# Performance work log

Hardware: AMD Instinct MI355X
Metric: run time of the kernel (lower is better)

The kernel has to match this reference:

```python
import jax
import jax.numpy as jnp
from jax import lax
import numpy as np

D_MODEL = 2048
BATCH = 8
SEQ = 2048
DEPTH = 2

N_A_LAYERS = DEPTH // 2
N_B_LAYERS = DEPTH - N_A_LAYERS

DEEPNORM_ALPHA = (2 * DEPTH) ** 0.25
DEEPNORM_BETA = (8 * DEPTH) ** -0.25
LN_EPS = 1e-5
MACARON_WEIGHT = 0.5

D_FF = ((8 * D_MODEL // 3 + 255) // 256) * 256

RET_HEADS = 8
RET_QK_DIM = D_MODEL // RET_HEADS
RET_V_DIM = 2 * D_MODEL // RET_HEADS
RET_CHUNK = 128
RET_ROPE_BASE = 10000.0

NSA_HEADS = 16
NSA_KV_GROUPS = 4
NSA_HEAD_DIM = D_MODEL // NSA_HEADS
NSA_HEADS_PER_GROUP = NSA_HEADS // NSA_KV_GROUPS
CMP_BLOCK = 32
CMP_STRIDE = 16
CMP_HIDDEN = 4 * NSA_HEAD_DIM
SLC_BLOCK = 64
SLC_TOP = 8
WINDOW = 512
NSA_QUERY_BLOCK = 64
FORCE_BONUS = 1e4

ROPE_THETA = 500000.0
ROPE_DIMS = NSA_HEAD_DIM // 4

NEG_INF = -1e30


def layer_norm(x, g, b):
    xf = x.astype(jnp.float32)
    mu = jnp.mean(xf, axis=-1, keepdims=True)
    var = jnp.mean(jnp.square(xf - mu), axis=-1, keepdims=True)
    return ((xf - mu) * lax.rsqrt(var + LN_EPS) * g.astype(jnp.float32) + b.astype(jnp.float32)).astype(x.dtype)


def swiglu(x, w_in, w_out):
    a, u = jnp.split(x @ w_in, 2, axis=-1)
    return (jax.nn.silu(a) * u) @ w_out


def rotary(x, pos, rot_dims, theta):
    half = rot_dims // 2
    inv_freq = jnp.power(jnp.float32(theta), -jnp.arange(half, dtype=jnp.float32) / half)
    ang = pos.astype(jnp.float32)[:, None] * inv_freq[None, :]
    cos, sin = jnp.cos(ang), jnp.sin(ang)
    xf = x.astype(jnp.float32)
    x1, x2 = xf[..., :half], xf[..., half:rot_dims]
    out = jnp.concatenate([x1 * cos - x2 * sin, x2 * cos + x1 * sin, xf[..., rot_dims:]], axis=-1)
    return out.astype(x.dtype)


def retention(x, w_in, gn_g, gn_b, w_out):
    bsz, t_len, _ = x.shape
    h, dk, dv = RET_HEADS, RET_QK_DIM, RET_V_DIM
    proj = x @ w_in
    q, k, v, g = jnp.split(proj, [h * dk, 2 * h * dk, 2 * h * dk + h * dv], axis=-1)
    heads = lambda t, d: t.reshape(bsz, t_len, h, d).transpose(0, 2, 1, 3)
    pos = jnp.arange(t_len)
    q = rotary(heads(q, dk), pos, dk, RET_ROPE_BASE).astype(jnp.float32)
    k = rotary(heads(k, dk), pos, dk, RET_ROPE_BASE).astype(jnp.float32) * (dk ** -0.5)
    v = heads(v, dv).astype(jnp.float32)

    log_gamma = jnp.log(1.0 - jnp.power(2.0, -5.0 - jnp.arange(h, dtype=jnp.float32)))
    c = RET_CHUNK
    n_chunks = t_len // c
    idx = jnp.arange(c, dtype=jnp.float32)
    diff = idx[:, None] - idx[None, :]
    decay_inner = jnp.where(diff >= 0, jnp.exp(log_gamma[:, None, None] * jnp.maximum(diff, 0.0)), 0.0)
    xi = jnp.exp(log_gamma[:, None] * (idx + 1.0))[..., None]
    zeta = jnp.exp(log_gamma[:, None] * (c - 1.0 - idx))[..., None]
    gamma_c = jnp.exp(log_gamma * c)[:, None, None]

    chunk = lambda t: t.reshape(bsz, h, n_chunks, c, t.shape[-1]).transpose(2, 0, 1, 3, 4)

    def step(state, inp):
        qi, ki, vi = inp
        s = jnp.einsum('bhnd,bhmd->bhnm', qi, ki) * decay_inner
        inner = jnp.einsum('bhnm,bhmv->bhnv', s, vi)
        cross = jnp.einsum('bhnd,bhdv->bhnv', qi, state) * xi
        new_state = jnp.einsum('bhmd,bhmv->bhdv', ki * zeta, vi) + gamma_c * state
        return new_state, inner + cross

    state0 = jnp.zeros((bsz, h, dk, dv), jnp.float32)
    _, out = lax.scan(step, state0, (chunk(q), chunk(k), chunk(v)))
    out = out.transpose(1, 0, 3, 2, 4).reshape(bsz, t_len, h, dv)
    mu = jnp.mean(out, axis=-1, keepdims=True)
    var = jnp.mean(jnp.square(out - mu), axis=-1, keepdims=True)
    gn = (out - mu) * lax.rsqrt(var + LN_EPS)
    gn = gn.reshape(bsz, t_len, h * dv) * gn_g.astype(jnp.float32) + gn_b.astype(jnp.float32)
    y = jax.nn.silu(g.astype(jnp.float32)) * gn
    return y.astype(x.dtype) @ w_out


def nsa_shared_kv(h, kv_w, cmp_pos, cmp_w1, cmp_b1, cmp_w2):
    bsz, t_len, _ = h.shape
    g, hd = NSA_KV_GROUPS, NSA_HEAD_DIM
    kv = (h @ kv_w).reshape(bsz, t_len, 6, g, hd).transpose(2, 0, 3, 1, 4)
    n_cmp = (t_len - CMP_BLOCK) // CMP_STRIDE + 1
    blk = jnp.arange(n_cmp)[:, None] * CMP_STRIDE + jnp.arange(CMP_BLOCK)[None, :]
    blocks = kv[0:2][:, :, :, blk, :] + cmp_pos[:, None, None, None]
    flat = blocks.reshape(2, bsz, g, n_cmp, CMP_BLOCK * hd)
    hid = jax.nn.gelu(jnp.einsum('cbgnf,cfe->cbgne', flat, cmp_w1) + cmp_b1[:, None, None, None])
    comp = jnp.einsum('cbgne,ced->cbgnd', hid, cmp_w2)
    pos = jnp.arange(t_len)
    cmp_end = jnp.arange(n_cmp) * CMP_STRIDE + CMP_BLOCK - 1
    k_cmp = rotary(comp[0], cmp_end, ROPE_DIMS, ROPE_THETA)
    v_cmp = comp[1]
    k_slc = rotary(kv[2], pos, ROPE_DIMS, ROPE_THETA)
    k_win = rotary(kv[4], pos, ROPE_DIMS, ROPE_THETA)
    return (k_cmp, v_cmp, k_slc, kv[3], k_win, kv[5])


def overlap_matrix(t_len):
    n_cmp = (t_len - CMP_BLOCK) // CMP_STRIDE + 1
    n_slc = t_len // SLC_BLOCK
    cs = np.arange(n_cmp)[:, None] * CMP_STRIDE
    ss = np.arange(n_slc)[None, :] * SLC_BLOCK
    return jnp.asarray(((cs < ss + SLC_BLOCK) & (cs + CMP_BLOCK > ss)).astype(np.float32))


def nsa_attention(x, kvs, w_in, w_out):
    k_cmp, v_cmp, k_slc, v_slc, k_win, v_win = kvs
    bsz, t_len, _ = x.shape
    h, g, hg, hd = NSA_HEADS, NSA_KV_GROUPS, NSA_HEADS_PER_GROUP, NSA_HEAD_DIM
    proj = x @ w_in
    q = proj[..., :h * hd].reshape(bsz, t_len, g, hg, hd).transpose(0, 2, 3, 1, 4)
    gates = jax.nn.sigmoid(proj[..., h * hd:].astype(jnp.float32)).reshape(bsz, t_len, g, hg, 3).transpose(0, 2, 3, 1, 4)
    pos = jnp.arange(t_len)
    q = rotary(q, pos, ROPE_DIMS, ROPE_THETA) * (hd ** -0.5)

    n_cmp = k_cmp.shape[2]
    cmp_end = jnp.arange(n_cmp) * CMP_STRIDE + CMP_BLOCK - 1
    cmp_mask = cmp_end[None, :] <= pos[:, None]
    has_cmp = jnp.any(cmp_mask, axis=-1).astype(jnp.float32)[:, None]
    s_cmp = jnp.einsum('bgitd,bgnd->bgitn', q, k_cmp).astype(jnp.float32)
    p_cmp = jax.nn.softmax(jnp.where(cmp_mask, s_cmp, NEG_INF), axis=-1) * has_cmp
    o_cmp = jnp.einsum('bgitn,bgnd->bgitd', p_cmp.astype(v_cmp.dtype), v_cmp)

    n_slc = t_len // SLC_BLOCK
    top = min(SLC_TOP, n_slc)
    p_slc = jnp.einsum('bgitn,nj->bgtj', p_cmp, overlap_matrix(t_len))
    blk_ids = jnp.arange(n_slc)
    cur = pos // SLC_BLOCK
    valid = (blk_ids * SLC_BLOCK)[None, :] <= pos[:, None]
    forced = (blk_ids[None, :] == 0) | (blk_ids[None, :] == cur[:, None]) | (blk_ids[None, :] == cur[:, None] - 1)
    score = jnp.where(valid, p_slc + jnp.where(forced, FORCE_BONUS, 0.0), -1.0)
    _, sel_idx = lax.top_k(score, top)

    k_slc_blk = k_slc.reshape(bsz, g, n_slc, SLC_BLOCK, hd)
    v_slc_blk = v_slc.reshape(bsz, g, n_slc, SLC_BLOCK, hd)
    pad = ((0, 0), (0, 0), (WINDOW, 0), (0, 0))
    k_win_pad = jnp.pad(k_win, pad)
    v_win_pad = jnp.pad(v_win, pad)
    qb_len = NSA_QUERY_BLOCK
    n_qb = t_len // qb_len
    gather = jax.vmap(jax.vmap(lambda kb, ib: kb[ib]))

    def block_fn(qb):
        s0 = qb * qb_len
        q_b = lax.dynamic_slice_in_dim(q, s0, qb_len, axis=3)
        t_b = s0 + jnp.arange(qb_len)
        idx_b = lax.dynamic_slice_in_dim(sel_idx, s0, qb_len, axis=2)
        kg = gather(k_slc_blk, idx_b).reshape(bsz, g, qb_len, top * SLC_BLOCK, hd)
        vg = gather(v_slc_blk, idx_b).reshape(bsz, g, qb_len, top * SLC_BLOCK, hd)
        tok = (idx_b[..., None] * SLC_BLOCK + jnp.arange(SLC_BLOCK)).reshape(bsz, g, qb_len, top * SLC_BLOCK)
        m_slc = tok <= t_b[:, None]
        s = jnp.einsum('bgiqd,bgqkd->bgiqk', q_b, kg).astype(jnp.float32)
        p = jax.nn.softmax(jnp.where(m_slc[:, :, None], s, NEG_INF), axis=-1)
        o_s = jnp.einsum('bgiqk,bgqkd->bgiqd', p.astype(vg.dtype), vg)
        kw = lax.dynamic_slice_in_dim(k_win_pad, s0, WINDOW + qb_len, axis=2)
        vw = lax.dynamic_slice_in_dim(v_win_pad, s0, WINDOW + qb_len, axis=2)
        kpos = s0 - WINDOW + jnp.arange(WINDOW + qb_len)
        m_win = (kpos[None, :] >= 0) & (kpos[None, :] <= t_b[:, None]) & (kpos[None, :] > t_b[:, None] - WINDOW)
        sw = jnp.einsum('bgiqd,bgkd->bgiqk', q_b, kw).astype(jnp.float32)
        pw = jax.nn.softmax(jnp.where(m_win, sw, NEG_INF), axis=-1)
        o_w = jnp.einsum('bgiqk,bgkd->bgiqd', pw.astype(vw.dtype), vw)
        return o_s, o_w

    o_slc, o_win = lax.map(block_fn, jnp.arange(n_qb))
    o_slc = jnp.moveaxis(o_slc, 0, 3).reshape(bsz, g, hg, t_len, hd)
    o_win = jnp.moveaxis(o_win, 0, 3).reshape(bsz, g, hg, t_len, hd)

    o = gates[..., 0:1] * o_cmp + gates[..., 1:2] * o_slc + gates[..., 2:3] * o_win
    o = o.astype(x.dtype).transpose(0, 3, 1, 2, 4).reshape(bsz, t_len, h * hd)
    return o @ w_out


def setup_inputs(seed: int = 0) -> dict:
    key = jax.random.key(seed)
    ks = jax.random.split(key, 24)
    f32 = jnp.float32

    def w(k, shape, fan_in, scale=1.0):
        return jax.random.normal(k, shape, f32) * (scale * fan_in ** -0.5)

    ret_cols = 2 * RET_HEADS * RET_QK_DIM + 2 * RET_HEADS * RET_V_DIM
    nsa_cols = NSA_HEADS * NSA_HEAD_DIM + 3 * NSA_HEADS
    return {
        "x": jax.random.normal(ks[0], (BATCH, SEQ, D_MODEL), f32),
        "ln_g": 1.0 + 0.02 * jax.random.normal(ks[1], (DEPTH, 3, D_MODEL), f32),
        "ln_b": 0.02 * jax.random.normal(ks[2], (DEPTH, 3, D_MODEL), f32),
        "ffn1_w_in": w(ks[3], (DEPTH, D_MODEL, 2 * D_FF), D_MODEL),
        "ffn1_w_out": w(ks[4], (DEPTH, D_FF, D_MODEL), D_FF, DEEPNORM_BETA),
        "ffn2_w_in": w(ks[5], (DEPTH, D_MODEL, 2 * D_FF), D_MODEL),
        "ffn2_w_out": w(ks[6], (DEPTH, D_FF, D_MODEL), D_FF, DEEPNORM_BETA),
        "ret_w_in": w(ks[7], (N_A_LAYERS, D_MODEL, ret_cols), D_MODEL),
        "ret_gn_g": 1.0 + 0.02 * jax.random.normal(ks[8], (N_A_LAYERS, RET_HEADS * RET_V_DIM), f32),
# ... rest of the reference not shown
```

## Files before the change

kernel.hip:

```cpp
#include <hip/hip_runtime.h>
#include <hip/hip_cooperative_groups.h>
#include <cstdint>
#include <cstdio>
namespace cg = cooperative_groups;

#define LAS __attribute__((address_space(3)))
typedef unsigned short bf16_t;
typedef short bf16x8 __attribute__((ext_vector_type(8)));
typedef short s16x4 __attribute__((ext_vector_type(4)));
typedef float f32x4 __attribute__((ext_vector_type(4)));
typedef float f32x16 __attribute__((ext_vector_type(16)));
typedef unsigned u32x4 __attribute__((ext_vector_type(4)));
typedef unsigned u32x2 __attribute__((ext_vector_type(2)));
typedef LAS unsigned char* ldsp;

constexpr int BATCH = 8, T = 2048, D = 2048, M = BATCH * T, FF = 5632;
constexpr int RETC = 12288;
constexpr int KVC = 3072, NQC = 2304;
constexpr float ALPHA = 1.41421356237f, LN_EPS = 1e-5f;
constexpr float QSCALE = 0.08838834764831845f * 1.4426950408889634f;
constexpr int RC = 64;

constexpr size_t MiB = 1u << 20;
constexpr size_t W_FFN1_IN = 0;
// ... 241 lines not shown
                for (int m = 0; m < 4; ++m)
#pragma unroll
                    for (int n = 0; n < 2; ++n) acc[a][b][m][n] = (f32x4){0.f, 0.f, 0.f, 0.f};
        cur = nxt; cA = nA; cB = nB; ++ui;
        if (wr == 1) PG8_BAR;
    }
    PG8_WAIT_V(0);
    PG8_BAR;
#undef PG8_SA
#undef PG8_SB
#undef PG8_STAGE
#undef PG8_LDA
#undef PG8_LDB
#undef PG8_MMA
#undef PG8_WAIT_V
#undef PG8_WAIT_L
#undef PG8_BAR
#undef PG8_SCHED
}
}

struct Params {
    const float* x; const float* ln_g; const float* ln_b;
    const float* ffn1_in; const float* ffn1_out; const float* ffn2_in; const float* ffn2_out;
    const float* ret_in; const float* gn_g; const float* gn_b; const float* ret_out;
    const float* kv_w; const float* cmp_pos; const float* cmp_w1; const float* cmp_b1; const float* cmp_w2;
    const float* nsa_q; const float* nsa_out;
    float* out; unsigned char* ws;
    int ph_lo, ph_hi;
};

__device__ __forceinline__ int dest_row(int n, int mode) { if (mode == 0) return n; const int isu = n >= FF ? 1 : 0, j = n - isu * FF; return (j >> 7) * 256 + isu * 128 + (j & 127); }
__device__ __forceinline__ void transpose_item(const float* W, int K, int N, bf16_t* WT, int mode, LAS float* scr, int item, int nblk, int lane) {
    const int kb = item / nblk, nb = item % nblk, k0 = 64 * kb, n0 = 32 * nb;
    const int nn = n0 + (lane & 31); const bool inb = nn < N;
#pragma unroll 8
    for (int i = 0; i < 32; ++i) { const int kk = 2 * i + (lane >> 5); scr[kk * 33 + (lane & 31)] = inb ? W[(size_t)(k0 + kk) * N + nn] : 0.f; }
    asm volatile("s_waitcnt lgkmcnt(0)" ::: "memory");
    const int c = lane & 7;
#pragma unroll
    for (int j = 0; j < 4; ++j) { const int n = (lane >> 3) + 8 * j; const LAS float* s = scr + (8 * c) * 33 + n;
        u32x4 o; o.x = pk2(s[0 * 33], s[1 * 33]); o.y = pk2(s[2 * 33], s[3 * 33]); o.z = pk2(s[4 * 33], s[5 * 33]); o.w = pk2(s[6 * 33], s[7 * 33]);
        *(u32x4*)(WT + (size_t)dest_row(n0 + n, mode) * K + k0 + 8 * c) = o; }
    asm volatile("s_waitcnt lgkmcnt(0)" ::: "memory");
}
__device__ __forceinline__ void convert_one(ldsp lds, const float* W, int K, int N, int Npad, int mode, bf16_t* WT) {
    const int tid = opaque_tid(), lane = tid & 63, wave = rfl(tid >> 6);
    LAS float* scr = (LAS float*)(lds + wave * 8448);
    const int gw = blockIdx.x * 8 + wave, NGW = gridDim.x * 8;
    const int nblk = Npad / 32, nitems = (K / 64) * nblk;
    for (int it = gw; it < nitems; it += NGW) transpose_item(W, K, N, WT, mode, scr, it, nblk, lane);
}

__device__ __forceinline__ void ln_phase(const float* Y, float* X, bf16_t* Xb, const float* g, const float* b) {
    const int tid = opaque_tid(), lane = tid & 63, wave = rfl(tid >> 6);
    const int gw = blockIdx.x * 8 + wave, NGW = gridDim.x * 8;
    f32x4 gv[8], bv[8];
#pragma unroll
    for (int j = 0; j < 8; ++j) { gv[j] = *(const f32x4*)(g + 4 * lane + 256 * j); bv[j] = *(const f32x4*)(b + 4 * lane + 256 * j); }
    for (int m = gw; m < M; m += NGW) {
        const f32x4* yr = (const f32x4*)(Y + (size_t)m * D) + lane; f32x4 v[8]; float s = 0.f;
#pragma unroll
        for (int j = 0; j < 8; ++j) { v[j] = yr[64 * j]; s += (v[j][0] + v[j][1]) + (v[j][2] + v[j][3]); }
        const float mean = wave_sum(s) * (1.f / D); float s2 = 0.f;
#pragma unroll
        for (int j = 0; j < 8; ++j) { v[j] = v[j] - mean; s2 += (v[j][0] * v[j][0] + v[j][1] * v[j][1]) + (v[j][2] * v[j][2] + v[j][3] * v[j][3]); }
        const float rstd = 1.f / sqrtf(wave_sum(s2) * (1.f / D) + LN_EPS);
        f32x4* xr = (f32x4*)(X + (size_t)m * D) + lane; u32x2* br = (u32x2*)(Xb + (size_t)m * D) + lane;
#pragma unroll
        for (int j = 0; j < 8; ++j) { const f32x4 o = v[j] * rstd * gv[j] + bv[j]; xr[64 * j] = o; u32x2 w; w.x = pk2(o[0], o[1]); w.y = pk2(o[2], o[3]); br[64 * j] = w; }
    }
}

__device__ __forceinline__ void ret_phase(ldsp lds, bf16_t* R) {
    const int tid = opaque_tid(), lane = tid & 63, w = rfl(tid >> 6), li = lane & 15, g4 = lane >> 4, tq = li >> 2, tp = li & 3;
    constexpr int QS = 528, VS = 272, SS = 144;
    ldsp Qs = lds, Ks = lds + 64 * QS, Vs = lds + 128 * QS, Ss = lds + 128 * QS + 64 * VS;
    const int G = gridDim.x, vcu = vcu_of();
    for (int u = vcu; u < 256; u += G) {
        const int b = u >> 5, h = (u >> 2) & 7, vs = u & 3;
        const float l2g = __builtin_log2f(1.f - ex2(-5.f - (float)h));
        const float gC = ex2(l2g * (float)RC);
        f32x4 St[16];
#pragma unroll
        for (int k = 0; k < 16; ++k) St[k] = (f32x4){0.f, 0.f, 0.f, 0.f};
        bf16_t* Rb = R + (size_t)b * T * RETC;
        const int qc = h * 256, kc = 2048 + h * 256, vc = 4096 + h * 512 + vs * 128, vbase = 16 * w;
        for (int c = 0; c < T / RC; ++c) {
            bf16_t* Rc = Rb + (size_t)(RC * c) * RETC;
            __syncthreads();
#pragma unroll
            for (int i = 0; i < 4; ++i) { const int p = tid + 512 * i, r = p >> 5, ch = p & 31;
                const u32x4 qv = *(const u32x4*)(Rc + (size_t)r * RETC + qc + ch * 8), kv = *(const u32x4*)(Rc + (size_t)r * RETC + kc + ch * 8);
                *(LAS u32x4*)(Qs + r * QS + ch * 16) = qv; *(LAS u32x4*)(Ks + r * QS + ch * 16) = kv; }
#pragma unroll
            for (int i = 0; i < 2; ++i) { const int p = tid + 512 * i, r = p >> 4, ch = p & 15;
                const u32x4 vv = *(const u32x4*)(Rc + (size_t)r * RETC + vc + ch * 8); *(LAS u32x4*)(Vs + r * VS + ch * 16) = vv; }
            __syncthreads();
            {
                const int nt = w >> 1;
#pragma unroll
                for (int mt2 = 0; mt2 < 2; ++mt2) { const int mt = 2 * (w & 1) + mt2; f32x4 acc = (f32x4){0.f, 0.f, 0.f, 0.f};
                    if (mt <= nt) {
#pragma unroll
                        for (int ks = 0; ks < 8; ++ks) { const bf16x8 a = *(const LAS bf16x8*)(Qs + (16 * nt + li) * QS + (32 * ks + 8 * g4) * 2), bb = *(const LAS bf16x8*)(Ks + (16 * mt + li) * QS + (32 * ks + 8 * g4) * 2); acc = mfma16(a, bb, acc); }
                    }
#pragma unroll
                    for (int i = 0; i < 4; ++i) { const int n = 16 * nt + 4 * g4 + i, mm = 16 * mt + li; const float val = (mm <= n) ? acc[i] * ex2(l2g * (float)(n - (RC - 1))) : 0.f; *(LAS bf16_t*)(Ss + n * SS + mm * 2) = (bf16_t)f2bf(val); }
                }
            }
            __syncthreads();
            bf16x8 vf[2];
#pragma unroll
            for (int ms = 0; ms < 2; ++ms) { const s16x4 lo = trrd(Vs + (32 * ms + 8 * g4 + tq) * VS + (vbase + 4 * tp) * 2), hi = trrd(Vs + (32 * ms + 8 * g4 + 4 + tq) * VS + (vbase + 4 * tp) * 2); vf[ms] = cat8(lo, hi); }
            bf16x8 sb[8];
#pragma unroll
            for (int ks = 0; ks < 8; ++ks) { u32x4 wv; wv.x = pk2(St[2 * ks][0], St[2 * ks][1]); wv.y = pk2(St[2 * ks][2], St[2 * ks][3]); wv.z = pk2(St[2 * ks + 1][0], St[2 * ks + 1][1]); wv.w = pk2(St[2 * ks + 1][2], St[2 * ks + 1][3]); sb[ks] = __builtin_bit_cast(bf16x8, wv); }
#pragma unroll
            for (int nt = 0; nt < 4; ++nt) {
                f32x4 o = (f32x4){0.f, 0.f, 0.f, 0.f}, cr = (f32x4){0.f, 0.f, 0.f, 0.f};
#pragma unroll
                for (int ms = 0; ms < 2; ++ms) if (32 * ms <= 16 * nt + 15) { const bf16x8 a = *(const LAS bf16x8*)(Ss + (16 * nt + li) * SS + (32 * ms + 8 * g4) * 2); o = mfma16(a, vf[ms], o); }
#pragma unroll
                for (int ks = 0; ks < 8; ++ks) { const s16x4 lo = *(const LAS s16x4*)(Qs + (16 * nt + li) * QS + (32 * ks + 4 * g4) * 2), hi = *(const LAS s16x4*)(Qs + (16 * nt + li) * QS + (32 * ks + 16 + 4 * g4) * 2); cr = mfma16(cat8(lo, hi), sb[ks], cr); }
#pragma unroll
                for (int i = 0; i < 4; ++i) { const int n = 16 * nt + 4 * g4 + i; const float val = o[i] + ex2(l2g * (float)(n + 1)) * cr[i]; Rc[(size_t)n * RETC + vc + vbase + li] = (bf16_t)f2bf(val); }
            }
#pragma unroll
            for (int kt = 0; kt < 16; ++kt) { St[kt] = St[kt] * gC;
#pragma unroll
                for (int ms = 0; ms < 2; ++ms) { const s16x4 lo = trrd(Ks + (32 * ms + 8 * g4 + tq) * QS + (16 * kt + 4 * tp) * 2), hi = trrd(Ks + (32 * ms + 8 * g4 + 4 + tq) * QS + (16 * kt + 4 * tp) * 2); St[kt] = mfma16(cat8(lo, hi), vf[ms], St[kt]); }
            }
        }
    }
    __syncthreads();
}

__device__ __forceinline__ void gn_phase(bf16_t* R, const float* gg, const float* gb) {
    const int tid = opaque_tid(), lane = tid & 63, wave = rfl(tid >> 6);
    const int gw = blockIdx.x * 8 + wave, NGW = gridDim.x * 8;
    for (int it = gw; it < M * 8; it += NGW) {
        const int row = it >> 3, h = it & 7;
        bf16_t* op = R + (size_t)row * RETC + 4096 + h * 512 + 8 * lane; bf16_t* gp = op + 4096;
        const u32x4 ov = *(const u32x4*)op, gv = *(const u32x4*)gp;
        float o[8] = {bflo(ov.x), bfhi(ov.x), bflo(ov.y), bfhi(ov.y), bflo(ov.z), bfhi(ov.z), bflo(ov.w), bfhi(ov.w)};
        float gt[8] = {bflo(gv.x), bfhi(gv.x), bflo(gv.y), bfhi(gv.y), bflo(gv.z), bfhi(gv.z), bflo(gv.w), bfhi(gv.w)};
        float s = 0.f;
#pragma unroll
        for (int i = 0; i < 8; ++i) s += o[i];
        const float mean = wave_sum(s) * (1.f / 512.f); float s2 = 0.f;
#pragma unroll
        for (int i = 0; i < 8; ++i) { o[i] -= mean; s2 += o[i] * o[i]; }
        const float rstd = 1.f / sqrtf(wave_sum(s2) * (1.f / 512.f) + LN_EPS);
        const f32x4 g0 = *(const f32x4*)(gg + h * 512 + 8 * lane), g1 = *(const f32x4*)(gg + h * 512 + 8 * lane + 4), b0 = *(const f32x4*)(gb + h * 512 + 8 * lane), b1 = *(const f32x4*)(gb + h * 512 + 8 * lane + 4);
        float y[8];
#pragma unroll
        for (int i = 0; i < 8; ++i) { const float gi = i < 4 ? g0[i & 3] : g1[i & 3], bi = i < 4 ? b0[i & 3] : b1[i & 3]; y[i] = siluf(gt[i]) * (o[i] * rstd * gi + bi); }
        u32x4 w; w.x = pk2(y[0], y[1]); w.y = pk2(y[2], y[3]); w.z = pk2(y[4], y[5]); w.w = pk2(y[6], y[7]); *(u32x4*)gp = w;
    }
}

__device__ __forceinline__ void cmp_gather_phase(const bf16_t* KV, const float* cmp_pos, bf16_t* A) {
    const size_t gt = (size_t)blockIdx.x * 512 + threadIdx.x, NT = (size_t)gridDim.x * 512;
    for (size_t p = gt; p < (size_t)2 * 4096 * 512; p += NT) {
        const int dch = (int)(p & 15), l = (int)((p >> 4) & 31), Rr = (int)((p >> 9) & 4095), c = (int)(p >> 21);
        const int n = Rr & 127, bg = Rr >> 7, b = bg >> 2, g = bg & 3;
        u32x4 w = (u32x4){0u, 0u, 0u, 0u};
// ... 3 lines not shown
            w.x = pk2(bflo(kv.x) + p0[0], bfhi(kv.x) + p0[1]); w.y = pk2(bflo(kv.y) + p0[2], bfhi(kv.y) + p0[3]); w.z = pk2(bflo(kv.z) + p1[0], bfhi(kv.z) + p1[1]); w.w = pk2(bflo(kv.w) + p1[2], bfhi(kv.w) + p1[3]);
        }
        *(u32x4*)(A + ((size_t)c * 4096 + Rr) * 4096 + l * 128 + dch * 8) = w;
    }
}
__device__ __forceinline__ void cmp2_phase(const bf16_t* Hc, const float* W2, const float* ncos, const float* nsin, bf16_t* Kc, bf16_t* Vc) {
    const int gt = blockIdx.x * 512 + threadIdx.x, NT = gridDim.x * 512;
    for (int p = gt; p < 2 * 4096 * 16; p += NT) {
        const int dq = p & 15, Rr = (p >> 4) & 4095, c = p >> 16;
        const bf16_t* hr = Hc + ((size_t)c * 4096 + Rr) * 512; const float* w2 = W2 + (size_t)c * 512 * 128 + dq;
        float acc[8];
#pragma unroll
        for (int i = 0; i < 8; ++i) acc[i] = 0.f;
        for (int e0 = 0; e0 < 512; e0 += 8) {
            const u32x4 hv = *(const u32x4*)(hr + e0);
            const float hh[8] = {bflo(hv.x), bfhi(hv.x), bflo(hv.y), bfhi(hv.y), bflo(hv.z), bfhi(hv.z), bflo(hv.w), bfhi(hv.w)};
#pragma unroll
            for (int e = 0; e < 8; ++e)
#pragma unroll
                for (int i = 0; i < 8; ++i) acc[i] += hh[e] * w2[(size_t)(e0 + e) * 128 + 16 * i];
        }
        const int n = Rr & 127;
        if (c == 0) { const int pos = (16 * n + 31) & (T - 1); const float cs = ncos[pos * 16 + dq], sn = nsin[pos * 16 + dq]; const float x1 = acc[0], x2 = acc[1]; acc[0] = x1 * cs - x2 * sn; acc[1] = x2 * cs + x1 * sn; }
        bf16_t* o = (c == 0 ? Kc : Vc) + (size_t)Rr * 128 + dq;
#pragma unroll
        for (int i = 0; i < 8; ++i) o[16 * i] = (bf16_t)f2bf(acc[i]);
    }
}

constexpr int KSTR = 272;
__device__ __forceinline__ void load_tile64(ldsp dst, const bf16_t* src, int ld, int tid) {
#pragma unroll
    for (int i = 0; i < 2; ++i) { const int p = tid + 512 * i, r = p >> 4, ch = p & 15; const u32x4 v = *(const u32x4*)(src + (size_t)r * ld + ch * 8); *(LAS u32x4*)(dst + r * KSTR + ch * 16) = v; }
}
__device__ __forceinline__ void attn_step(ldsp Kt, ldsp Vt, const bf16x8 (&qf)[8], float& mrow, float& lrow, f32x16 (&Oc)[4], int kp0, int t, int lo, bool en, int ql, int h5, int lane) {
    f32x16 s[2];
#pragma unroll
    for (int kb = 0; kb < 2; ++kb) { s[kb] = (f32x16){};
#pragma unroll
        for (int ks = 0; ks < 8; ++ks) { const bf16x8 a = *(const LAS bf16x8*)(Kt + (32 * kb + ql) * KSTR + (16 * ks + 8 * h5) * 2); s[kb] = mfma32(a, qf[ks], s[kb]); }
        __builtin_amdgcn_sched_barrier(0); }
    float mx = -1e30f;
    const int hiL = t - kp0 - 4 * h5, loL = lo - kp0 - 4 * h5;
#pragma unroll
    for (int kb = 0; kb < 2; ++kb)
#pragma unroll
        for (int r = 0; r < 16; ++r) { const int cr = 32 * kb + (r & 3) + 8 * (r >> 2); const bool v = en && cr <= hiL && cr > loL; s[kb][r] = v ? s[kb][r] : -1e30f; mx = fmaxf(mx, s[kb][r]); }
    mx = fmaxf(mx, __shfl_xor(mx, 32));
    const float mnew = fmaxf(mrow, mx), al = ex2(mrow - mnew); mrow = mnew;
    float ps = 0.f;
#pragma unroll
    for (int kb = 0; kb < 2; ++kb)
#pragma unroll
        for (int r = 0; r < 16; ++r) { const float p = s[kb][r] > -1e29f ? ex2(s[kb][r] - mnew) : 0.f; s[kb][r] = p; ps += p; }
    lrow = lrow * al + ps;
#pragma unroll
    for (int d = 0; d < 4; ++d) Oc[d] = Oc[d] * al;
    const int li = lane & 15, tq = li >> 2, tp = li & 3, gi = (lane >> 4) & 1;
#pragma unroll
    for (int kb = 0; kb < 2; ++kb)
#pragma unroll
        for (int sx = 0; sx < 2; ++sx) {
            u32x4 pw; pw.x = pk2(s[kb][8 * sx + 0], s[kb][8 * sx + 1]); pw.y = pk2(s[kb][8 * sx + 2], s[kb][8 * sx + 3]); pw.z = pk2(s[kb][8 * sx + 4], s[kb][8 * sx + 5]); pw.w = pk2(s[kb][8 * sx + 6], s[kb][8 * sx + 7]);
            const bf16x8 pf = __builtin_bit_cast(bf16x8, pw);
            const int kbase = 32 * kb + 16 * sx + 4 * h5;
#pragma unroll
// ... 64 lines not shown
                    u32x4 pw; pw.x = pk2(s[kb][8 * sx + 0], s[kb][8 * sx + 1]); pw.y = pk2(s[kb][8 * sx + 2], s[kb][8 * sx + 3]); pw.z = pk2(s[kb][8 * sx + 4], s[kb][8 * sx + 5]); pw.w = pk2(s[kb][8 * sx + 6], s[kb][8 * sx + 7]);
                    const bf16x8 pf = __builtin_bit_cast(bf16x8, pw); const int kbase = 32 * kb + 16 * sx + 4 * h5;
#pragma unroll
                    for (int d = 0; d < 4; ++d) { const int cb = 32 * d + 16 * gi + 4 * tp;
                        const s16x4 lo4 = trrd(Vt + (kbase + tq) * KSTR + cb * 2), hi4 = trrd(Vt + (kbase + 8 + tq) * KSTR + cb * 2);
                        Oc[d] = mfma32(cat8(lo4, hi4), pf, Oc[d]); }
                    __builtin_amdgcn_sched_barrier(0);
                }
#pragma unroll
            for (int d = 0; d < 4; ++d)
#pragma unroll
                for (int r = 0; r < 8; ++r) Oa[d][r] = pk2(Oc[d][2 * r] * gate[0], Oc[d][2 * r + 1] * gate[0]);
        }
        __syncthreads();
        if (tid < 64) {
            float sc[32];
#pragma unroll
            for (int j = 0; j < 32; ++j) sc[j] = (PS[(0 * 64 + tid) * 32 + j] + PS[(1 * 64 + tid) * 32 + j]) + (PS[(2 * 64 + tid) * 32 + j] + PS[(3 * 64 + tid) * 32 + j]);
            const int cur = qb; unsigned sel = 1u | (1u << cur) | (cur > 0 ? (1u << (cur - 1)) : 0u);
            const int need = 8 - __builtin_popcount(sel);
#pragma unroll
            for (int it = 0; it < 5; ++it) if (it < need) { float best = -1.f; int bj = -1;
#pragma unroll
                for (int j = 1; j < 32; ++j) { const bool ok = (j <= cur - 2) && !((sel >> j) & 1u); if (ok && sc[j] > best) { best = sc[j]; bj = j; } }
                if (bj >= 0) sel |= 1u << bj; }
            SEL[tid] = sel; atomicOr((unsigned*)UNI, sel);
        }
        __syncthreads();
        const unsigned mysel = SEL[tqi], uni = UNI[0];
        {
            float mrow = -1e30f, lrow = 0.f; f32x16 Oc[4];
#pragma unroll
            for (int d = 0; d < 4; ++d) Oc[d] = (f32x16){};
            for (int j = 0; j <= qb; ++j) { if (!((uni >> j) & 1u)) continue;
                __syncthreads();
                const bf16_t* kb_ = KV + ((size_t)b * T + 64 * j) * KVC + g * 128;
                load_tile64(Kt, kb_ + 2 * 512, KVC, tid); load_tile64(Vt, kb_ + 3 * 512, KVC, tid);
                __syncthreads();
                attn_step(Kt, Vt, qf, mrow, lrow, Oc, 64 * j, t, -1, ((mysel >> j) & 1u) != 0u, ql, h5, lane);
            }
            lrow += __shfl_xor(lrow, 32); const float sc = gate[1] / lrow;
#pragma unroll
            for (int d = 0; d < 4; ++d)
#pragma unroll
                for (int r = 0; r < 8; ++r) Oa[d][r] = pk2(bflo(Oa[d][r]) + Oc[d][2 * r] * sc, bfhi(Oa[d][r]) + Oc[d][2 * r + 1] * sc);
        }
        {
            float mrow = -1e30f, lrow = 0.f; f32x16 Oc[4];
#pragma unroll
            for (int d = 0; d < 4; ++d) Oc[d] = (f32x16){};
            for (int j = (qb > 8 ? qb - 8 : 0); j <= qb; ++j) {
                __syncthreads();
                const bf16_t* kb_ = KV + ((size_t)b * T + 64 * j) * KVC + g * 128;
                load_tile64(Kt, kb_ + 4 * 512, KVC, tid); load_tile64(Vt, kb_ + 5 * 512, KVC, tid);
                __syncthreads();
                attn_step(Kt, Vt, qf, mrow, lrow, Oc, 64 * j, t, t - 512, true, ql, h5, lane);
            }
            lrow += __shfl_xor(lrow, 32); const float sc = gate[2] / lrow;
            bf16_t* op = O + row * D + (4 * g + hh) * 128 + 4 * h5;
#pragma unroll
            for (int d = 0; d < 4; ++d)
#pragma unroll
                for (int rr = 0; rr < 4; ++rr) { u32x2 wv;
                    wv.x = pk2(bflo(Oa[d][2 * rr]) + Oc[d][4 * rr] * sc, bfhi(Oa[d][2 * rr]) + Oc[d][4 * rr + 1] * sc);
                    wv.y = pk2(bflo(Oa[d][2 * rr + 1]) + Oc[d][4 * rr + 2] * sc, bfhi(Oa[d][2 * rr + 1]) + Oc[d][4 * rr + 3] * sc);
                    *(u32x2*)(op + 32 * d + 8 * rr) = wv; }
        }
    }
    __syncthreads();
}

#ifndef COSF
#define COSF cosf
#define SINF sinf
#endif
#ifndef GMASK
#define GMASK 0xffff
#endif
constexpr int NPHASE = 26;
typedef const __attribute__((address_space(4))) Params* cparams_t;
__device__ __forceinline__ cparams_t kparams() { const __attribute__((address_space(4))) void* q = (const __attribute__((address_space(4))) void*)__builtin_amdgcn_kernarg_segment_ptr(); asm volatile("" : "+s"(q)); return (cparams_t)q; }
#define PHASE_BEGIN if (lo <= ph && ph < hi) { cparams_t pp = kparams(); unsigned char* ws = pp->ws; bf16_t* Xb = (bf16_t*)(ws + WS_XB); bf16_t* KVb = (bf16_t*)(ws + WS_KV); bf16_t* R = (bf16_t*)(ws + WS_R); bf16_t* Hb = (bf16_t*)(ws + WS_R + R_H); \
    float* rcos = (float*)(ws + WS_ROPE_R); float* rsin = rcos + 2048 * 128; float* ncos = (float*)(ws + WS_ROPE_N); float* nsin = ncos + 2048 * 16; (void)Xb; (void)KVb; (void)R; (void)Hb; (void)rcos; (void)rsin; (void)ncos; (void)nsin;
#define PHASE_END } if (lo <= ph && ph + 1 < hi) grid.sync(); ++ph;

template <int layer> __device__ __forceinline__ void run_layer(ldsp lds, cg::grid_group& grid, const int lo, const int hi, int& ph, const int G) {
        PHASE_BEGIN
            pg8::Gemm g{Xb, (const bf16_t*)(ws + W_FFN1_IN), M, 2 * FF, D, D}; pg8::StaticOrder S; S.init(M, 2 * FF, G, (int)blockIdx.x);
            pg8::Epi<pg8::EPI_SWIGLU> E{Hb, nullptr, FF, 0.f, 0.f, nullptr, nullptr};
// ... 41 lines not shown
            PHASE_END
            PHASE_BEGIN
                pg8::Gemm g{(const bf16_t*)(ws + WS_R + R_O), (const bf16_t*)(ws + W_NSA_OUT), M, D, D, D}; pg8::StaticOrder S; S.init(M, D, G, (int)blockIdx.x);
                pg8::Epi<pg8::EPI_RESID> E{pp->out, pp->out, D, ALPHA, 1.0f, nullptr, nullptr};
                if (GMASK & (1 << 5)) pg8::gemm_phase(lds, g, S, E);
            PHASE_END
        }
        PHASE_BEGIN
            ln_phase(pp->out, pp->out, Xb, pp->ln_g + layer * 3 * D + D, pp->ln_b + layer * 3 * D + D);
        PHASE_END
        PHASE_BEGIN
            pg8::Gemm g{Xb, (const bf16_t*)(ws + W_FFN2_IN), M, 2 * FF, D, D}; pg8::StaticOrder S; S.init(M, 2 * FF, G, (int)blockIdx.x);
            pg8::Epi<pg8::EPI_SWIGLU> E{Hb, nullptr, FF, 0.f, 0.f, nullptr, nullptr};
            if (GMASK & (1 << 6)) pg8::gemm_phase(lds, g, S, E);
        PHASE_END
        PHASE_BEGIN
            pg8::Gemm g{Hb, (const bf16_t*)(ws + W_FFN2_OUT), M, D, FF, FF}; pg8::StaticOrder S; S.init(M, D, G, (int)blockIdx.x);
            pg8::Epi<pg8::EPI_RESID> E{pp->out, pp->out, D, ALPHA, 0.5f, nullptr, nullptr};
            if (GMASK & (1 << 7)) pg8::gemm_phase(lds, g, S, E);
        PHASE_END
        PHASE_BEGIN
            ln_phase(pp->out, pp->out, Xb, pp->ln_g + layer * 3 * D + 2 * D, pp->ln_b + layer * 3 * D + 2 * D);
        PHASE_END
        if constexpr (layer == 0) {
            PHASE_BEGIN
                pg8::Gemm g{Xb, (const bf16_t*)(ws + W_KV), M, KVC, D, D}; pg8::StaticOrder S; S.init(M, KVC, G, (int)blockIdx.x);
                pg8::Epi<pg8::EPI_KV> E{KVb, nullptr, KVC, 1.f, 0.f, ncos, nsin};
                if (GMASK & (1 << 8)) pg8::gemm_phase(lds, g, S, E);
            PHASE_END
            PHASE_BEGIN
                cmp_gather_phase(KVb, pp->cmp_pos, (bf16_t*)(ws + WS_R + R_ACMP));
            PHASE_END
            PHASE_BEGIN
                pg8::Gemm g{(const bf16_t*)(ws + WS_R + R_ACMP), (const bf16_t*)(ws + W_CMP1), 8192, 1024, 4096, 4096}; pg8::CmpOrder S{G, (int)blockIdx.x};
                pg8::Epi<pg8::EPI_CMP1> E{(bf16_t*)(ws + WS_R + R_HC), pp->cmp_b1, 512, 0.f, 0.f, nullptr, nullptr};
                if (GMASK & (1 << 9)) pg8::gemm_phase(lds, g, S, E);
            PHASE_END
            PHASE_BEGIN
                cmp2_phase((const bf16_t*)(ws + WS_R + R_HC), pp->cmp_w2, ncos, nsin, (bf16_t*)(ws + WS_KC), (bf16_t*)(ws + WS_VC));
                __syncthreads();
                convert_one(lds, pp->ffn1_in + (size_t)D * 2 * FF, D, 2 * FF, 2 * FF, 1, (bf16_t*)(ws + W_FFN1_IN));
                convert_one(lds, pp->ffn1_out + (size_t)FF * D, FF, D, D, 0, (bf16_t*)(ws + W_FFN1_OUT));
                convert_one(lds, pp->ffn2_in + (size_t)D * 2 * FF, D, 2 * FF, 2 * FF, 1, (bf16_t*)(ws + W_FFN2_IN));
                convert_one(lds, pp->ffn2_out + (size_t)FF * D, FF, D, D, 0, (bf16_t*)(ws + W_FFN2_OUT));
                convert_one(lds, pp->nsa_q, D, 2096, NQC, 0, (bf16_t*)(ws + W_NSA_Q));
                convert_one(lds, pp->nsa_out, D, D, D, 0, (bf16_t*)(ws + W_NSA_OUT));
            PHASE_END
        }
    }

__global__ void __launch_bounds__(512, 2) yoco_fwd(Params p) {
    extern __shared__ __attribute__((aligned(16))) unsigned char lds_raw[];
    ldsp lds = (ldsp)lds_raw;
    cg::grid_group grid = cg::this_grid();
    const int G = gridDim.x;
    const int lo = p.ph_lo, hi = p.ph_hi;
    int ph = 0;
    PHASE_BEGIN
        convert_one(lds, pp->ffn1_in, D, 2 * FF, 2 * FF, 1, (bf16_t*)(ws + W_FFN1_IN));
        convert_one(lds, pp->ffn1_out, FF, D, D, 0, (bf16_t*)(ws + W_FFN1_OUT));
        convert_one(lds, pp->ffn2_in, D, 2 * FF, 2 * FF, 1, (bf16_t*)(ws + W_FFN2_IN));
        convert_one(lds, pp->ffn2_out, FF, D, D, 0, (bf16_t*)(ws + W_FFN2_OUT));
        convert_one(lds, pp->ret_in, D, RETC, RETC, 0, (bf16_t*)(ws + W_RET_IN));
        convert_one(lds, pp->ret_out, 4096, D, D, 0, (bf16_t*)(ws + W_RET_OUT));
        convert_one(lds, pp->kv_w, D, KVC, KVC, 0, (bf16_t*)(ws + W_KV));
        convert_one(lds, pp->cmp_w1, 4096, 512, 512, 0, (bf16_t*)(ws + W_CMP1));
        convert_one(lds, pp->cmp_w1 + (size_t)4096 * 512, 4096, 512, 512, 0, (bf16_t*)(ws + W_CMP1) + (size_t)512 * 4096);
        const size_t gt = (size_t)blockIdx.x * 512 + threadIdx.x, NT = (size_t)G * 512;
        for (size_t i = gt; i < (size_t)2048 * 128; i += NT) { const int pos = (int)(i >> 7), f = (int)(i & 127); const float inv = powf(10000.f, -(float)f / 128.f); const float ang = (float)pos * inv; rcos[i] = COSF(ang); rsin[i] = SINF(ang); }
        for (size_t i = gt; i < (size_t)2048 * 16; i += NT) { const int pos = (int)(i >> 4), f = (int)(i & 15); const float inv = powf(500000.f, -(float)f / 16.f); const float ang = (float)pos * inv; ncos[i] = COSF(ang); nsin[i] = SINF(ang); }
        for (size_t i = gt; i < (size_t)M * D / 8; i += NT) { const f32x4 a = *(const f32x4*)(pp->x + i * 8), b2 = *(const f32x4*)(pp->x + i * 8 + 4); u32x4 w; w.x = pk2(a[0], a[1]); w.y = pk2(a[2], a[3]); w.z = pk2(b2[0], b2[1]); w.w = pk2(b2[2], b2[3]); *(u32x4*)(Xb + i * 8) = w; }
    PHASE_END

    run_layer<0>(lds, grid, lo, hi, ph, G);
    run_layer<1>(lds, grid, lo, hi, ph, G);
#undef PHASE_BEGIN
#undef PHASE_END
}

// ... 23 lines not shown
```

Measured before the change: 7.857 ms.

## Prefetch retention and NSA tiles, widen weight transpose, overlap conversion with CMP GEMM

Several independent changes. The fp32-to-bf16 weight transpose now handles 64x64 tiles with vectorized float4 loads. The retention chunk loop and the NSA selected and sliding-window loops prefetch the next tile into registers while computing on the current one, with sched barriers added. The layer-1 weight conversion moves out of the cmp2 phase and runs on blocks 64 and up, concurrently with the compression GEMM restricted to the first 64 blocks. The costs are higher register pressure, larger LDS scratch per wave, and the risk that the CMP GEMM's ordering assumes all blocks take part.

```diff
diff --git a/kernel.hip b/kernel.hip
--- a/kernel.hip
+++ b/kernel.hip
@@ -297,24 +297,31 @@
 
 __device__ __forceinline__ int dest_row(int n, int mode) { if (mode == 0) return n; const int isu = n >= FF ? 1 : 0, j = n - isu * FF; return (j >> 7) * 256 + isu * 128 + (j & 127); }
 __device__ __forceinline__ void transpose_item(const float* W, int K, int N, bf16_t* WT, int mode, LAS float* scr, int item, int nblk, int lane) {
-    const int kb = item / nblk, nb = item % nblk, k0 = 64 * kb, n0 = 32 * nb;
-    const int nn = n0 + (lane & 31); const bool inb = nn < N;
-#pragma unroll 8
-    for (int i = 0; i < 32; ++i) { const int kk = 2 * i + (lane >> 5); scr[kk * 33 + (lane & 31)] = inb ? W[(size_t)(k0 + kk) * N + nn] : 0.f; }
+    const int kb = item / nblk, nb = item % nblk, k0 = 64 * kb, n0 = 64 * nb;
+    const int nq = 4 * (lane & 15), kr = lane >> 4;
+    const bool inb = (n0 + nq) < N;
+    f32x4 v[16];
+#pragma unroll
+    for (int i = 0; i < 16; ++i) v[i] = inb ? *(const f32x4*)(W + (size_t)(k0 + 4 * i + kr) * N + n0 + nq) : (f32x4){0.f, 0.f, 0.f, 0.f};
+#pragma unroll
+    for (int i = 0; i < 16; ++i) { LAS float* d = scr + (4 * i + kr) * 65 + nq; d[0] = v[i][0]; d[1] = v[i][1]; d[2] = v[i][2]; d[3] = v[i][3]; }
     asm volatile("s_waitcnt lgkmcnt(0)" ::: "memory");
     const int c = lane & 7;
 #pragma unroll
-    for (int j = 0; j < 4; ++j) { const int n = (lane >> 3) + 8 * j; const LAS float* s = scr + (8 * c) * 33 + n;
-        u32x4 o; o.x = pk2(s[0 * 33], s[1 * 33]); o.y = pk2(s[2 * 33], s[3 * 33]); o.z = pk2(s[4 * 33], s[5 * 33]); o.w = pk2(s[6 * 33], s[7 * 33]);
+    for (int j = 0; j < 8; ++j) { const int n = (lane >> 3) + 8 * j; const LAS float* sp = scr + (8 * c) * 65 + n;
+        u32x4 o; o.x = pk2(sp[0 * 65], sp[1 * 65]); o.y = pk2(sp[2 * 65], sp[3 * 65]); o.z = pk2(sp[4 * 65], sp[5 * 65]); o.w = pk2(sp[6 * 65], sp[7 * 65]);
         *(u32x4*)(WT + (size_t)dest_row(n0 + n, mode) * K + k0 + 8 * c) = o; }
     asm volatile("s_waitcnt lgkmcnt(0)" ::: "memory");
 }
+__device__ __forceinline__ void convert_part(ldsp lds, const float* W, int K, int N, int Npad, int mode, bf16_t* WT, int gw, int NGW) {
+    const int tid = opaque_tid(), lane = tid & 63, wave = rfl(tid >> 6);
+    LAS float* scr = (LAS float*)(lds + wave * 16640);
+    const int nblk = Npad / 64, nitems = (K / 64) * nblk;
+    for (int it = gw; it < nitems; it += NGW) transpose_item(W, K, N, WT, mode, scr, it, nblk, lane);
+}
 __device__ __forceinline__ void convert_one(ldsp lds, const float* W, int K, int N, int Npad, int mode, bf16_t* WT) {
-    const int tid = opaque_tid(), lane = tid & 63, wave = rfl(tid >> 6);
-    LAS float* scr = (LAS float*)(lds + wave * 8448);
-    const int gw = blockIdx.x * 8 + wave, NGW = gridDim.x * 8;
-    const int nblk = Npad / 32, nitems = (K / 64) * nblk;
-    for (int it = gw; it < nitems; it += NGW) transpose_item(W, K, N, WT, mode, scr, it, nblk, lane);
+    const int wave = rfl((int)threadIdx.x >> 6);
+    convert_part(lds, W, K, N, Npad, mode, WT, blockIdx.x * 8 + wave, gridDim.x * 8);
 }
 
 __device__ __forceinline__ void ln_phase(const float* Y, float* X, bf16_t* Xb, const float* g, const float* b) {
@@ -338,7 +345,7 @@
 }
 
 __device__ __forceinline__ void ret_phase(ldsp lds, bf16_t* R) {
-    const int tid = opaque_tid(), lane = tid & 63, w = rfl(tid >> 6), li = lane & 15, g4 = lane >> 4, tq = li >> 2, tp = li & 3;
+    const int tid = opaque_tid(), lane = tid & 63, w = rfl(tid >> 6);
     constexpr int QS = 528, VS = 272, SS = 144;
     ldsp Qs = lds, Ks = lds + 64 * QS, Vs = lds + 128 * QS, Ss = lds + 128 * QS + 64 * VS;
     const int G = gridDim.x, vcu = vcu_of();
@@ -351,17 +358,22 @@
         for (int k = 0; k < 16; ++k) St[k] = (f32x4){0.f, 0.f, 0.f, 0.f};
         bf16_t* Rb = R + (size_t)b * T * RETC;
         const int qc = h * 256, kc = 2048 + h * 256, vc = 4096 + h * 512 + vs * 128, vbase = 16 * w;
+        u32x4 pq[4], pk[4], pv[2];
+#define RET_GLOAD(cc) do { const bf16_t* Rn_ = Rb + (size_t)(RC * (cc)) * RETC; \
+            _Pragma("unroll") for (int i = 0; i < 4; ++i) { const int p = tid + 512 * i, r = p >> 5, ch = p & 31; pq[i] = *(const u32x4*)(Rn_ + (size_t)r * RETC + qc + ch * 8); pk[i] = *(const u32x4*)(Rn_ + (size_t)r * RETC + kc + ch * 8); } \
+            _Pragma("unroll") for (int i = 0; i < 2; ++i) { const int p = tid + 512 * i, r = p >> 4, ch = p & 15; pv[i] = *(const u32x4*)(Rn_ + (size_t)r * RETC + vc + ch * 8); } } while (0)
+        RET_GLOAD(0);
         for (int c = 0; c < T / RC; ++c) {
             bf16_t* Rc = Rb + (size_t)(RC * c) * RETC;
             __syncthreads();
 #pragma unroll
-            for (int i = 0; i < 4; ++i) { const int p = tid + 512 * i, r = p >> 5, ch = p & 31;
-                const u32x4 qv = *(const u32x4*)(Rc + (size_t)r * RETC + qc + ch * 8), kv = *(const u32x4*)(Rc + (size_t)r * RETC + kc + ch * 8);
-                *(LAS u32x4*)(Qs + r * QS + ch * 16) = qv; *(LAS u32x4*)(Ks + r * QS + ch * 16) = kv; }
-#pragma unroll
-            for (int i = 0; i < 2; ++i) { const int p = tid + 512 * i, r = p >> 4, ch = p & 15;
-                const u32x4 vv = *(const u32x4*)(Rc + (size_t)r * RETC + vc + ch * 8); *(LAS u32x4*)(Vs + r * VS + ch * 16) = vv; }
+            for (int i = 0; i < 4; ++i) { const int p = tid + 512 * i, r = p >> 5, ch = p & 31; *(LAS u32x4*)(Qs + r * QS + ch * 16) = pq[i]; *(LAS u32x4*)(Ks + r * QS + ch * 16) = pk[i]; }
+#pragma unroll
+            for (int i = 0; i < 2; ++i) { const int p = tid + 512 * i, r = p >> 4, ch = p & 15; *(LAS u32x4*)(Vs + r * VS + ch * 16) = pv[i]; }
             __syncthreads();
+            if (c + 1 < T / RC) RET_GLOAD(c + 1);
+            int lane_o = lane; asm volatile("" : "+v"(lane_o));
+            const int li = lane_o & 15, g4 = lane_o >> 4, tq = li >> 2, tp = li & 3;
             {
                 const int nt = w >> 1;
 #pragma unroll
@@ -390,14 +402,17 @@
                 for (int ks = 0; ks < 8; ++ks) { const s16x4 lo = *(const LAS s16x4*)(Qs + (16 * nt + li) * QS + (32 * ks + 4 * g4) * 2), hi = *(const LAS s16x4*)(Qs + (16 * nt + li) * QS + (32 * ks + 16 + 4 * g4) * 2); cr = mfma16(cat8(lo, hi), sb[ks], cr); }
 #pragma unroll
                 for (int i = 0; i < 4; ++i) { const int n = 16 * nt + 4 * g4 + i; const float val = o[i] + ex2(l2g * (float)(n + 1)) * cr[i]; Rc[(size_t)n * RETC + vc + vbase + li] = (bf16_t)f2bf(val); }
+                __builtin_amdgcn_sched_barrier(0);
             }
 #pragma unroll
             for (int kt = 0; kt < 16; ++kt) { St[kt] = St[kt] * gC;
 #pragma unroll
                 for (int ms = 0; ms < 2; ++ms) { const s16x4 lo = trrd(Ks + (32 * ms + 8 * g4 + tq) * QS + (16 * kt + 4 * tp) * 2), hi = trrd(Ks + (32 * ms + 8 * g4 + 4 + tq) * QS + (16 * kt + 4 * tp) * 2); St[kt] = mfma16(cat8(lo, hi), vf[ms], St[kt]); }
+                if (kt & 1) __builtin_amdgcn_sched_barrier(0);
             }
         }
     }
+#undef RET_GLOAD
     __syncthreads();
 }
 
@@ -467,6 +482,17 @@
 __device__ __forceinline__ void load_tile64(ldsp dst, const bf16_t* src, int ld, int tid) {
 #pragma unroll
     for (int i = 0; i < 2; ++i) { const int p = tid + 512 * i, r = p >> 4, ch = p & 15; const u32x4 v = *(const u32x4*)(src + (size_t)r * ld + ch * 8); *(LAS u32x4*)(dst + r * KSTR + ch * 16) = v; }
+}
+struct TileRegs { u32x4 k0, k1, v0, v1; };
+__device__ __forceinline__ void tile_gload(TileRegs& r, const bf16_t* kp, const bf16_t* vp, int ld, int tid) {
+    const int p0 = tid, p1 = tid + 512;
+    r.k0 = *(const u32x4*)(kp + (size_t)(p0 >> 4) * ld + (p0 & 15) * 8); r.k1 = *(const u32x4*)(kp + (size_t)(p1 >> 4) * ld + (p1 & 15) * 8);
+    r.v0 = *(const u32x4*)(vp + (size_t)(p0 >> 4) * ld + (p0 & 15) * 8); r.v1 = *(const u32x4*)(vp + (size_t)(p1 >> 4) * ld + (p1 & 15) * 8);
+}
+__device__ __forceinline__ void tile_lstore(ldsp Kt, ldsp Vt, const TileRegs& r, int tid) {
+    const int p0 = tid, p1 = tid + 512;
+    *(LAS u32x4*)(Kt + (p0 >> 4) * KSTR + (p0 & 15) * 16) = r.k0; *(LAS u32x4*)(Kt + (p1 >> 4) * KSTR + (p1 & 15) * 16) = r.k1;
+    *(LAS u32x4*)(Vt + (p0 >> 4) * KSTR + (p0 & 15) * 16) = r.v0; *(LAS u32x4*)(Vt + (p1 >> 4) * KSTR + (p1 & 15) * 16) = r.v1;
 }
 __device__ __forceinline__ void attn_step(ldsp Kt, ldsp Vt, const bf16x8 (&qf)[8], float& mrow, float& lrow, f32x16 (&Oc)[4], int kp0, int t, int lo, bool en, int ql, int h5, int lane) {
     f32x16 s[2];
@@ -597,12 +623,19 @@
             float mrow = -1e30f, lrow = 0.f; f32x16 Oc[4];
 #pragma unroll
             for (int d = 0; d < 4; ++d) Oc[d] = (f32x16){};
-            for (int j = 0; j <= qb; ++j) { if (!((uni >> j) & 1u)) continue;
+            const bf16_t* kvb = KV + (size_t)b * T * KVC + g * 128;
+            unsigned rem = uni & (0xffffffffu >> (31 - qb));
+            int j = __builtin_ctz(rem); rem &= rem - 1u;
+            TileRegs tr; tile_gload(tr, kvb + (size_t)(64 * j) * KVC + 2 * 512, kvb + (size_t)(64 * j) * KVC + 3 * 512, KVC, tid);
+            for (;;) {
                 __syncthreads();
-                const bf16_t* kb_ = KV + ((size_t)b * T + 64 * j) * KVC + g * 128;
-                load_tile64(Kt, kb_ + 2 * 512, KVC, tid); load_tile64(Vt, kb_ + 3 * 512, KVC, tid);
+                tile_lstore(Kt, Vt, tr, tid);
                 __syncthreads();
+                int jn = -1;
+                if (rem) { jn = __builtin_ctz(rem); rem &= rem - 1u; tile_gload(tr, kvb + (size_t)(64 * jn) * KVC + 2 * 512, kvb + (size_t)(64 * jn) * KVC + 3 * 512, KVC, tid); }
                 attn_step(Kt, Vt, qf, mrow, lrow, Oc, 64 * j, t, -1, ((mysel >> j) & 1u) != 0u, ql, h5, lane);
+                if (jn < 0) break;
+                j = jn;
             }
             lrow += __shfl_xor(lrow, 32); const float sc = gate[1] / lrow;
 #pragma unroll
@@ -614,12 +647,18 @@
             float mrow = -1e30f, lrow = 0.f; f32x16 Oc[4];
 #pragma unroll
             for (int d = 0; d < 4; ++d) Oc[d] = (f32x16){};
-            for (int j = (qb > 8 ? qb - 8 : 0); j <= qb; ++j) {
+            const bf16_t* kvb = KV + (size_t)b * T * KVC + g * 128;
+            int j = (qb > 8 ? qb - 8 : 0);
+            TileRegs tr; tile_gload(tr, kvb + (size_t)(64 * j) * KVC + 4 * 512, kvb + (size_t)(64 * j) * KVC + 5 * 512, KVC, tid);
+            for (;;) {
                 __syncthreads();
-                const bf16_t* kb_ = KV + ((size_t)b * T + 64 * j) * KVC + g * 128;
-                load_tile64(Kt, kb_ + 4 * 512, KVC, tid); load_tile64(Vt, kb_ + 5 * 512, KVC, tid);
+                tile_lstore(Kt, Vt, tr, tid);
                 __syncthreads();
+                const int jn = j + 1;
+                if (jn <= qb) tile_gload(tr, kvb + (size_t)(64 * jn) * KVC + 4 * 512, kvb + (size_t)(64 * jn) * KVC + 5 * 512, KVC, tid);
                 attn_step(Kt, Vt, qf, mrow, lrow, Oc, 64 * j, t, t - 512, true, ql, h5, lane);
+                if (jn > qb) break;
+                j = jn;
             }
             lrow += __shfl_xor(lrow, 32); const float sc = gate[2] / lrow;
             bf16_t* op = O + row * D + (4 * g + hh) * 128 + 4 * h5;
@@ -727,19 +766,22 @@
                 cmp_gather_phase(KVb, pp->cmp_pos, (bf16_t*)(ws + WS_R + R_ACMP));
             PHASE_END
             PHASE_BEGIN
+                if (blockIdx.x < 64) {
                 pg8::Gemm g{(const bf16_t*)(ws + WS_R + R_ACMP), (const bf16_t*)(ws + W_CMP1), 8192, 1024, 4096, 4096}; pg8::CmpOrder S{G, (int)blockIdx.x};
                 pg8::Epi<pg8::EPI_CMP1> E{(bf16_t*)(ws + WS_R + R_HC), pp->cmp_b1, 512, 0.f, 0.f, nullptr, nullptr};
-                if (GMASK & (1 << 9)) pg8::gemm_phase(lds, g, S, E);
+                pg8::gemm_phase(lds, g, S, E);
+                } else {
+                const int gw = ((int)blockIdx.x - 64) * 8 + rfl((int)threadIdx.x >> 6), NGW = (G - 64) * 8;
+                convert_part(lds, pp->ffn1_in + (size_t)D * 2 * FF, D, 2 * FF, 2 * FF, 1, (bf16_t*)(ws + W_FFN1_IN), gw, NGW);
+                convert_part(lds, pp->ffn1_out + (size_t)FF * D, FF, D, D, 0, (bf16_t*)(ws + W_FFN1_OUT), gw, NGW);
+                convert_part(lds, pp->ffn2_in + (size_t)D * 2 * FF, D, 2 * FF, 2 * FF, 1, (bf16_t*)(ws + W_FFN2_IN), gw, NGW);
+                convert_part(lds, pp->ffn2_out + (size_t)FF * D, FF, D, D, 0, (bf16_t*)(ws + W_FFN2_OUT), gw, NGW);
+                convert_part(lds, pp->nsa_q, D, 2096, NQC, 0, (bf16_t*)(ws + W_NSA_Q), gw, NGW);
+                convert_part(lds, pp->nsa_out, D, D, D, 0, (bf16_t*)(ws + W_NSA_OUT), gw, NGW);
+                }
             PHASE_END
             PHASE_BEGIN
                 cmp2_phase((const bf16_t*)(ws + WS_R + R_HC), pp->cmp_w2, ncos, nsin, (bf16_t*)(ws + WS_KC), (bf16_t*)(ws + WS_VC));
-                __syncthreads();
-                convert_one(lds, pp->ffn1_in + (size_t)D * 2 * FF, D, 2 * FF, 2 * FF, 1, (bf16_t*)(ws + W_FFN1_IN));
-                convert_one(lds, pp->ffn1_out + (size_t)FF * D, FF, D, D, 0, (bf16_t*)(ws + W_FFN1_OUT));
-                convert_one(lds, pp->ffn2_in + (size_t)D * 2 * FF, D, 2 * FF, 2 * FF, 1, (bf16_t*)(ws + W_FFN2_IN));
-                convert_one(lds, pp->ffn2_out + (size_t)FF * D, FF, D, D, 0, (bf16_t*)(ws + W_FFN2_OUT));
-                convert_one(lds, pp->nsa_q, D, 2096, NQC, 0, (bf16_t*)(ws + W_NSA_Q));
-                convert_one(lds, pp->nsa_out, D, D, D, 0, (bf16_t*)(ws + W_NSA_OUT));
             PHASE_END
         }
     }
```

Measured after the change: 7.304 ms. 7.0% less time.
